# Kernel optimization log

Measured on AMD Instinct MI355X. Metric: run time of the kernel, lower is better.

## Reference

```python
"""Hybrid bidirectional encoder block (Hymba-style parallel head groups).

One layer: RMSNorm -> single combined input projection whose columns are split
between two token mixers that read the same normalised input:
  A) bidirectional HGRN2 gated linear recurrence with state expansion
     (8 heads, key/state dim 128, value dim 128), chunkwise form, one scan per
     direction with separate forget-gate projections and lower bounds;
  B) chunked gMLP spatial gating unit (8 head groups, 128x128 position-mixing
     matrix per group over chunks of 128 positions, full / non-causal).
Group outputs are normalised, concatenated and sent through one output
projection; residual add; RMSNorm + SwiGLU FFN; residual add; Gemma-3n style
per-layer input embedding gated by the residual stream; final RMSNorm.

Inputs:  x (BATCH, SEQ, D_MODEL) f32, p (DEPTH, BATCH, SEQ, 256) f32, weights.
Output:  (BATCH, SEQ, D_MODEL).
"""
import jax, jax.numpy as jnp
from jax import lax

D_MODEL = 2048
BATCH = 2
SEQ = 16384
DEPTH = 1

PLE_DIM = 256
MIX_WIDTH = D_MODEL
HGRN_WIDTH = MIX_WIDTH // 2
SGU_WIDTH = MIX_WIDTH - HGRN_WIDTH
HGRN_HEAD_DIM = 128
HGRN_HEADS = HGRN_WIDTH // HGRN_HEAD_DIM
HGRN_CHUNK = 64
SGU_CHUNK = 128
SGU_HEADS = 8
SGU_HEAD_DIM = SGU_WIDTH // SGU_HEADS
FFN_HIDDEN = -(-(8 * D_MODEL) // (3 * 256)) * 256
IN_COLS = 5 * HGRN_WIDTH + 2 * SGU_WIDTH
EPS = 1e-6


def _rmsnorm(x, g):
    xf = x.astype(jnp.float32)
    y = xf * lax.rsqrt(jnp.mean(xf * xf, axis=-1, keepdims=True) + EPS)
    return (y * g.astype(jnp.float32)).astype(x.dtype)


def _layernorm(x, g, b):
    xf = x.astype(jnp.float32)
    mu = jnp.mean(xf, axis=-1, keepdims=True)
    xc = xf - mu
    y = xc * lax.rsqrt(jnp.mean(xc * xc, axis=-1, keepdims=True) + EPS)
    return (y * g.astype(jnp.float32) + b.astype(jnp.float32)).astype(x.dtype)


def _gla_chunkwise(q, k, v, log_f):
    """S_t = diag(f_t) S_{t-1} + k_t^T v_t ; o_t = q_t S_t (forward order).
    q, k, log_f: (B,H,L,K) f32; v: (B,H,L,V) f32. Returns (B,H,L,V)."""
    B, H, L, K = q.shape
    V = v.shape[-1]
    n = L // HGRN_CHUNK

    def to_chunks(t):
        return t.reshape(B, H, n, HGRN_CHUNK, t.shape[-1]).transpose(2, 0, 1, 3, 4)

    mask = jnp.tril(jnp.ones((HGRN_CHUNK, HGRN_CHUNK), dtype=bool))[:, :, None]

    def step(S, inp):
        qi, ki, vi, gi = inp
        b = jnp.cumsum(gi, axis=2)
        diff = b[:, :, :, None, :] - b[:, :, None, :, :]
        decay = jnp.exp(jnp.where(mask, diff, -jnp.inf))
        scores = jnp.einsum('bhtk,bhsk,bhtsk->bhts', qi, ki, decay)
        o = (jnp.einsum('bhts,bhsv->bhtv', scores, vi)
             + jnp.einsum('bhtk,bhkv->bhtv', qi * jnp.exp(b), S))
        b_last = b[:, :, -1:, :]
        S = (jnp.exp(b_last[:, :, 0, :])[..., None] * S
             + jnp.einsum('bhsk,bhsv->bhkv', ki * jnp.exp(b_last - b), vi))
        return S, o

    S0 = jnp.zeros((B, H, K, V), jnp.float32)
    _, o = lax.scan(step, S0, (to_chunks(q), to_chunks(k), to_chunks(v), to_chunks(log_f)))
    return o.transpose(1, 2, 0, 3, 4).reshape(B, H, L, V)


def _hgrn2_bidir(q_raw, zf, zb, i_raw, g_raw, lb_f, lb_b, onorm_g):
    """Bidirectional HGRN2. Inputs (B,L,HGRN_WIDTH); lb_*: (HGRN_WIDTH,)."""
    B, L, _ = q_raw.shape

    def heads(t):
        return t.astype(jnp.float32).reshape(B, L, HGRN_HEADS, HGRN_HEAD_DIM).transpose(0, 2, 1, 3)

    q = jax.nn.silu(heads(q_raw))
    v = heads(i_raw)

    def gates(z, lb):
        z = heads(z)
        lb = lb.astype(jnp.float32).reshape(HGRN_HEADS, 1, HGRN_HEAD_DIM)
        log_f = jnp.log(lb + (1.0 - lb) * jax.nn.sigmoid(z))
        k = (1.0 - lb) * jax.nn.sigmoid(-z)
        return k, log_f

    k_f, lf_f = gates(zf, lb_f)
    k_b, lf_b = gates(zb, lb_b)
    flip = lambda t: jnp.flip(t, axis=2)
    o_fwd = _gla_chunkwise(q, k_f, v, lf_f)
    o_bwd = flip(_gla_chunkwise(flip(q), flip(k_b), flip(v), flip(lf_b)))
    o = o_fwd + o_bwd
    o = o * lax.rsqrt(jnp.mean(o * o, axis=-1, keepdims=True) + EPS)
    o = o * onorm_g.astype(jnp.float32) * jax.nn.silu(heads(g_raw))
    return o.transpose(0, 2, 1, 3).reshape(B, L, HGRN_WIDTH).astype(q_raw.dtype)


def _sgu(u_raw, v_raw, ln_g, ln_b, w_s, b_s):
    """gMLP spatial gating over chunks of SGU_CHUNK positions, per head group.
    u_raw, v_raw: (B,L,SGU_WIDTH); w_s: (G,P,P); b_s: (G,P)."""
    B, L, _ = u_raw.shape
    u = jax.nn.gelu(u_raw, approximate=False)
    v = _layernorm(jax.nn.gelu(v_raw, approximate=False), ln_g, ln_b)
    vc = v.reshape(B, L // SGU_CHUNK, SGU_CHUNK, SGU_HEADS, SGU_HEAD_DIM)
    mixed = jnp.einsum('gts,bnsgd->bntgd', w_s, vc) + b_s.T[:, :, None]
    return u * mixed.reshape(B, L, SGU_WIDTH)


def setup_inputs(seed: int = 0) -> dict:
    key = jax.random.key(seed)
    ks = jax.random.split(key, 24)
    nrm = lambda k, shape, s: jax.random.normal(k, shape, jnp.float32) * s
    gain = lambda k, shape: 1.0 + nrm(k, shape, 0.02)
    return {
        "x": nrm(ks[0], (BATCH, SEQ, D_MODEL), 1.0),
        "p": nrm(ks[1], (DEPTH, BATCH, SEQ, PLE_DIM), 1.0),
        "norm_mix_g": gain(ks[2], (DEPTH, D_MODEL)),
        "w_in": nrm(ks[3], (DEPTH, D_MODEL, IN_COLS), D_MODEL ** -0.5),
        "lb_fwd_logits": nrm(ks[4], (DEPTH + 1, HGRN_WIDTH), 0.1),
        "lb_bwd_logits": nrm(ks[5], (DEPTH + 1, HGRN_WIDTH), 0.1),
        "hgrn_onorm_g": gain(ks[6], (DEPTH, HGRN_HEAD_DIM)),
        "sgu_ln_g": gain(ks[7], (DEPTH, SGU_WIDTH)),
        "sgu_ln_b": nrm(ks[8], (DEPTH, SGU_WIDTH), 0.02),
        "sgu_w": nrm(ks[9], (DEPTH, SGU_HEADS, SGU_CHUNK, SGU_CHUNK), SGU_CHUNK ** -0.5),
        "sgu_b": gain(ks[10], (DEPTH, SGU_HEADS, SGU_CHUNK)),
        "sgu_onorm_g": gain(ks[11], (DEPTH, SGU_WIDTH)),
        "w_out": nrm(ks[12], (DEPTH, MIX_WIDTH, D_MODEL), MIX_WIDTH ** -0.5),
        "norm_ffn_g": gain(ks[13], (DEPTH, D_MODEL)),
        "w_gate": nrm(ks[14], (DEPTH, D_MODEL, FFN_HIDDEN), D_MODEL ** -0.5),
        "w_up": nrm(ks[15], (DEPTH, D_MODEL, FFN_HIDDEN), D_MODEL ** -0.5),
        "w_down": nrm(ks[16], (DEPTH, FFN_HIDDEN, D_MODEL), FFN_HIDDEN ** -0.5),
        "norm_ple_g": gain(ks[17], (DEPTH, D_MODEL)),
        "w_ple_gate": nrm(ks[18], (DEPTH, D_MODEL, D_MODEL), D_MODEL ** -0.5),
        "w_ple_proj": nrm(ks[19], (DEPTH, PLE_DIM, D_MODEL), PLE_DIM ** -0.5),
        "final_norm_g": gain(ks[20], (D_MODEL,)),
    }


def reference(x, p, norm_mix_g, w_in, lb_fwd_logits, lb_bwd_logits, hgrn_onorm_g,
              sgu_ln_g, sgu_ln_b, sgu_w, sgu_b, sgu_onorm_g, w_out, norm_ffn_g,
              w_gate, w_up, w_down, norm_ple_g, w_ple_gate, w_ple_proj, final_norm_g):
    lb_f_all = jnp.cumsum(jax.nn.softmax(lb_fwd_logits.astype(jnp.float32), axis=0), axis=0)
    lb_b_all = jnp.cumsum(jax.nn.softmax(lb_bwd_logits.astype(jnp.float32), axis=0), axis=0)
    W, S = HGRN_WIDTH, SGU_WIDTH
    split_at = [W, 2 * W, 3 * W, 4 * W, 5 * W, 5 * W + S]
    h = x
    for layer in range(DEPTH):
        xn = _rmsnorm(h, norm_mix_g[layer])
        proj = xn @ w_in[layer]
        q_r, zf, zb, i_r, g_r, u_r, v_r = jnp.split(proj, split_at, axis=-1)
        a = _hgrn2_bidir(q_r, zf, zb, i_r, g_r, lb_f_all[layer], lb_b_all[layer],
                         hgrn_onorm_g[layer])
        s = _sgu(u_r, v_r, sgu_ln_g[layer], sgu_ln_b[layer], sgu_w[layer], sgu_b[layer])
        s = _rmsnorm(s, sgu_onorm_g[layer])
        h = h + jnp.concatenate([a, s], axis=-1) @ w_out[layer]
        hn = _rmsnorm(h, norm_ffn_g[layer])
        h = h + (jax.nn.silu(hn @ w_gate[layer]) * (hn @ w_up[layer])) @ w_down[layer]
        hp = _rmsnorm(h, norm_ple_g[layer])
        h = h + jax.nn.sigmoid(hp @ w_ple_gate[layer]) * (p[layer] @ w_ple_proj[layer])
    return _rmsnorm(h, final_norm_g)
```

## Files before the change

kernel.hip:

```cpp
#include <hip/hip_runtime.h>
#include <hip/hip_cooperative_groups.h>
#include <cstdio>
#include <cstdint>
namespace cg = cooperative_groups;

#ifndef MK_N_LAUNCHES
#define MK_N_LAUNCHES 1
#endif

#define LAS __attribute__((address_space(3)))
typedef unsigned short bf16_t;
typedef short bf16x8 __attribute__((ext_vector_type(8)));
typedef float f32x4 __attribute__((ext_vector_type(4)));
typedef float f32x2 __attribute__((ext_vector_type(2)));
typedef unsigned u32x4 __attribute__((ext_vector_type(4)));
typedef unsigned u32x2 __attribute__((ext_vector_type(2)));

constexpr int BATCH = 2, SEQ = 16384, M = BATCH * SEQ, DM = 2048, INC = 7168, FF = 5632, PLE = 256;
constexpr int NHEAD = 8, NCHUNK = SEQ / 64;
constexpr float EPS = 1e-6f;
constexpr int C_Q = 0, C_ZF = 1024, C_ZB = 2048, C_I = 3072, C_G = 4096, C_U = 5120, C_V = 6144;
constexpr size_t PT_TILE = 8192, PT_SEG = 8 * PT_TILE, PT_CHUNK = 7 * PT_SEG;

constexpr size_t MiB = 1u << 20;
constexpr size_t WS_CTL = 0;
constexpr size_t WS_WIN = 1 * MiB, WS_WOUT = 29 * MiB, WS_WGU = 37 * MiB, WS_WDN = 81 * MiB, WS_WPG = 103 * MiB, WS_WPP = 111 * MiB, WS_SGUW = 112 * MiB;
constexpr size_t WS_PBF = 113 * MiB, WS_DEC = 129 * MiB, WS_PROJ = 133 * MiB, WS_CAT = 581 * MiB, WS_HB = 709 * MiB, WS_SEG = 965 * MiB, WS_CARRY = 981 * MiB, WS_DSEG = 997 * MiB, WS_END = 998 * MiB;
constexpr size_t WS_ACT = WS_PROJ, WS_PP = WS_CAT, WS_S = WS_HB;
constexpr int CT_LBF = 0, CT_LBB = 1024, CT_VSUM = 16384, CT_VSSQ = CT_VSUM + M, CT_SSQ1 = CT_VSSQ + M, CT_SSQ2 = CT_SSQ1 + M, CT_SSQ3 = CT_SSQ2 + M;
static_assert((size_t)(CT_SSQ3 + M) * 4 <= 1 * MiB, "ctl");

constexpr int LDS_BYTES = 147456;
constexpr size_t WS_BAR = 768 * 1024;
constexpr int LDS_BARST = 147200;

typedef __bf16 bf16v2 __attribute__((ext_vector_type(2)));
__device__ __forceinline__ unsigned cvt_pk_bf16(float lo, float hi) { const f32x2 v = {lo, hi}; const bf16v2 r = __builtin_convertvector(v, bf16v2); return __builtin_bit_cast(unsigned, r); }
__device__ __forceinline__ float bf2f(unsigned short h) { return __uint_as_float((unsigned)h << 16); }
__device__ __forceinline__ float bflo(unsigned w) { return __uint_as_float(w << 16); }
__device__ __forceinline__ float bfhi(unsigned w) { return __uint_as_float(w & 0xffff0000u); }
__device__ __forceinline__ float h2f(unsigned short h) { return (float)__builtin_bit_cast(_Float16, h); }
__device__ __forceinline__ unsigned short f2h(float f) { return __builtin_bit_cast(unsigned short, (_Float16)f); }
__device__ __forceinline__ float fsigmoid(float x) { return __builtin_amdgcn_rcpf(1.0f + __expf(-x)); }
__device__ __forceinline__ float fsilu(float x) { return x * fsigmoid(x); }
__device__ __forceinline__ float wave_sum(float v) {
#pragma unroll
    for (int o = 1; o < 64; o <<= 1) v += __shfl_xor(v, o);
    return v;
}
__device__ __forceinline__ void atomic_addf(float* p, float v) { __hip_atomic_fetch_add(p, v, __ATOMIC_RELAXED, __HIP_MEMORY_SCOPE_AGENT); }
__device__ __forceinline__ float gelu1(float v) {
    const float av = __builtin_fabsf(v), t = __builtin_amdgcn_rcpf(av * 0.2316418882f + 1.0f);
    float q = t * 0.5307027145f + (-0.7265760135f); q = q * t + 0.7107068705f; q = q * t + (-0.142248368f); q = q * t + 0.127414796f; q = q * t;
    const float e = __builtin_amdgcn_exp2f((v * v) * (-0.72134752044f));
    const float m = v * (q * e);
    return v < 0.f ? m : v - m;
}

__device__ __forceinline__ int fresh_tid();
typedef _Float16 f16v2 __attribute__((ext_vector_type(2)));
__device__ __forceinline__ f32x2 exp2_pk(f32x2 v) { f32x2 r; r.x = __builtin_amdgcn_exp2f(v.x); r.y = __builtin_amdgcn_exp2f(v.y); return r; }
__device__ __forceinline__ f32x2 rcp_pk(f32x2 v) { f32x2 r; r.x = __builtin_amdgcn_rcpf(v.x); r.y = __builtin_amdgcn_rcpf(v.y); return r; }
__device__ __forceinline__ f32x2 log2_pk(f32x2 v) { f32x2 r; r.x = __builtin_amdgcn_logf(v.x); r.y = __builtin_amdgcn_logf(v.y); return r; }
__device__ __forceinline__ f32x2 sigmoid_pk(f32x2 x) { return rcp_pk(exp2_pk(x * (-1.4426950408889634f)) + 1.0f); }
__device__ __forceinline__ f32x2 silu_pk(f32x2 x) { return x * sigmoid_pk(x); }
__device__ __forceinline__ f32x2 gelu_pk(f32x2 v) {
    const f32x2 av = __builtin_elementwise_abs(v), d = av * 0.2316418882f + 1.0f;
    const f32x2 t = rcp_pk(d);
    f32x2 q = t * 0.5307027145f + (-0.7265760135f); q = q * t + 0.7107068705f; q = q * t + (-0.142248368f); q = q * t + 0.127414796f; q = q * t;
    const f32x2 e = exp2_pk((v * v) * (-0.72134752044f));
    const f32x2 m = v * (q * e), r = v - m;
    f32x2 o; o.x = v.x < 0.f ? m.x : r.x; o.y = v.y < 0.f ? m.y : r.y; return o;
}
__device__ __forceinline__ unsigned cvt_pk_bf16v(f32x2 v) { const bf16v2 r = __builtin_convertvector(v, bf16v2); return __builtin_bit_cast(unsigned, r); }
__device__ __forceinline__ unsigned cvt_pk_f16v(f32x2 v) { const f16v2 r = __builtin_convertvector(v, f16v2); return __builtin_bit_cast(unsigned, r); }
namespace pg8 {
constexpr int BM = 256, BK = 64, HALF = 128, HTB = HALF * BK * 2, STAGE_BYTES = 8 * HTB, NXCD = 8, WGM = 8;
__host__ __device__ __forceinline__ int lds_byte(int r, int c) { const int st = (r >> 4) * 2 + (c >> 5), rr = r & 15, cc = c & 31, ob = rr * 64 + cc * 2; return st * 1024 + (ob ^ (((ob >> 9) & 1) << 5)); }
__host__ __device__ __forceinline__ void stage_rc(int b, int& R, int& C) { const int st = b / 1024, sb = b % 1024, swz = sb ^ (((sb >> 9) & 1) << 5); R = (st >> 1) * 16 + swz / 64; C = (st & 1) * 32 + (swz % 64) / 2; }
__host__ __device__ __forceinline__ int perm32(int rho) { const int n = rho >> 4, i = rho & 15; return 8 * (i >> 2) + 4 * n + (i & 3); }

struct Unit { int pm, pn; };
struct Gemm { const bf16_t* A; const bf16_t* Bt; int M, N, K; };

struct StaticOrder {
    int nM, nN, nwg, G, c;
    __host__ __device__ __forceinline__ void init(int M_, int N_, int G_, int c_) { nM = M_ / BM; nN = N_ / BM; nwg = nM * nN; G = G_; c = c_; }
// ... 407 lines not shown
#pragma unroll
        for (int q = 0; q < 8; ++q) e[q] = *(const LAS unsigned short*)(sp + q * TRP);
        u32x4 o; o.x = e[0] | ((unsigned)e[1] << 16); o.y = e[2] | ((unsigned)e[3] << 16); o.z = e[4] | ((unsigned)e[5] << 16); o.w = e[6] | ((unsigned)e[7] << 16);
        *(u32x4*)(WT + (size_t)(d0 + n) * K + k0 + 8 * c) = o; }
    LDS_WAIT(); asm volatile("" ::: "memory");
}
__device__ __forceinline__ void p0_prologue(Frame& F) {
    PHASE_IDS();
    LAS unsigned char* scr = F.lds + wave * 16384;
    const int gw = F.bid * 8 + wave, NGW = F.G * 8;
    const int gt = F.bid * 512 + tid, NGT = F.G * 512;
    constexpr int I_IN = (DM / 64) * (INC / 64), I_OUT = (DM / 64) * (DM / 64), I_G = (DM / 64) * (FF / 64), I_DN = (FF / 64) * (DM / 64), I_PP = (PLE / 64) * (DM / 64);
    constexpr int NITEMS = I_IN + I_OUT + 2 * I_G + I_DN + I_OUT + I_PP;
    for (int it = gw; it < NITEMS; it += NGW) {
        int r = it;
        if (r < I_IN) { p0_transpose_item(F_w_in, DM, INC, F_WIN, nullptr, 0, scr, r, lane); continue; } r -= I_IN;
        if (r < I_OUT) { p0_transpose_item(F_w_out, DM, DM, F_WOUT, nullptr, 0, scr, r, lane); continue; } r -= I_OUT;
        if (r < I_G) { p0_transpose_item(F_w_gate, DM, FF, F_WGU, F_norm_ffn_g, 1, scr, r, lane); continue; } r -= I_G;
        if (r < I_G) { p0_transpose_item(F_w_up, DM, FF, F_WGU, F_norm_ffn_g, 2, scr, r, lane); continue; } r -= I_G;
        if (r < I_DN) { p0_transpose_item(F_w_down, FF, DM, F_WDN, nullptr, 0, scr, r, lane); continue; } r -= I_DN;
        if (r < I_OUT) { p0_transpose_item(F_w_pg, DM, DM, F_WPG, F_norm_ple_g, 0, scr, r, lane); continue; } r -= I_OUT;
        p0_transpose_item(F_w_pp, PLE, DM, F_WPP, nullptr, 0, scr, r, lane);
    }
    {
        f32x4 gv[8];
#pragma unroll
        for (int j = 0; j < 8; ++j) gv[j] = *((const f32x4*)F_norm_mix_g + lane + 64 * j);
        for (int m = gw; m < M; m += 2 * NGW) {
            const int m2 = (m + NGW < M) ? m + NGW : m;
            const f32x4* xr = (const f32x4*)(F_x + (size_t)m * DM) + lane; const f32x4* xr2 = (const f32x4*)(F_x + (size_t)m2 * DM) + lane;
            f32x4 v[8], v2[8]; float sa = 0.f, sb = 0.f;
#pragma unroll
            for (int j = 0; j < 8; ++j) { v[j] = xr[64 * j]; v2[j] = xr2[64 * j]; }
#pragma unroll
            for (int j = 0; j < 8; ++j) { sa += (v[j][0] * v[j][0] + v[j][1] * v[j][1]) + (v[j][2] * v[j][2] + v[j][3] * v[j][3]); sb += (v2[j][0] * v2[j][0] + v2[j][1] * v2[j][1]) + (v2[j][2] * v2[j][2] + v2[j][3] * v2[j][3]); }
            const float rs = __builtin_amdgcn_rsqf(wave_sum(sa) * (1.0f / DM) + EPS), rs2 = __builtin_amdgcn_rsqf(wave_sum(sb) * (1.0f / DM) + EPS);
            u32x2* o = (u32x2*)(F_HB + (size_t)m * DM) + lane; u32x2* o2 = (u32x2*)(F_HB + (size_t)m2 * DM) + lane;
#pragma unroll
            for (int j = 0; j < 8; ++j) { u32x2 w; w.x = cvt_pk_bf16(v[j][0] * rs * gv[j][0], v[j][1] * rs * gv[j][1]); w.y = cvt_pk_bf16(v[j][2] * rs * gv[j][2], v[j][3] * rs * gv[j][3]); o[64 * j] = w;
                u32x2 w2; w2.x = cvt_pk_bf16(v2[j][0] * rs2 * gv[j][0], v2[j][1] * rs2 * gv[j][1]); w2.y = cvt_pk_bf16(v2[j][2] * rs2 * gv[j][2], v2[j][3] * rs2 * gv[j][3]); o2[64 * j] = w2; }
        }
    }
    for (int i = gt; i < M * PLE / 4; i += NGT) { const f32x4 v = ((const f32x4*)F_p)[i]; u32x2 w; w.x = cvt_pk_bf16(v[0], v[1]); w.y = cvt_pk_bf16(v[2], v[3]); ((u32x2*)F_PBF)[i] = w; }
    for (int i = gt; i < 8 * 128 * 128 / 4; i += NGT) { const f32x4 v = ((const f32x4*)F_sgu_w)[i]; u32x2 w; w.x = cvt_pk_bf16(v[0], v[1]); w.y = cvt_pk_bf16(v[2], v[3]); ((u32x2*)F_SGUW)[i] = w; }
    for (int i = gt; i < 2048; i += NGT) { const float* l = (i < 1024) ? F_lbfl : F_lbbl; const int c = i & 1023; const float a = l[c], b = l[1024 + c], mx = fmaxf(a, b), ea = __expf(a - mx), eb = __expf(b - mx);
        F_ctl[(i < 1024 ? CT_LBF : CT_LBB) + c] = ea / (ea + eb); }
    for (int i = gt; i < 5 * M; i += NGT) F_ctl[CT_VSUM + i] = 0.f;
}

__device__ __forceinline__ bf16x8 ldfrag(const LAS unsigned char* base, int pitch, int row, int kbyte) { return *(const LAS bf16x8*)(base + row * pitch + kbyte); }
#define MFMA16(a, b, c) __builtin_amdgcn_mfma_f32_16x16x32_bf16((b), (a), (c), 0, 0, 0)

constexpr int P128 = 272, P64 = 144;
constexpr int H_QT = 0, H_KT = H_QT + 64 * P128, H_QTB = H_KT + 64 * P128, H_KTB = H_QTB + 64 * P128, H_SS = H_KTB + 64 * P128, H_VT = H_SS + 128 * P128, H_PB = H_VT + 128 * P64, H_TOT = H_PB + 64 * P64, H_RSX = H_TOT + 4096, H_END = H_RSX + 512;
constexpr int H_RAWF = 0, H_RAWB = 16384, H_RAWQ = 32768, H_RAWV = 49152;
static_assert(H_RAWV + 16384 <= H_SS && H_END <= 147200, "raw alias / lds");
static_assert(H_END <= LDS_BYTES, "lds");

__device__ __forceinline__ u32x4 pack8(const float* v) { u32x4 w; w.x = cvt_pk_bf16(v[0], v[1]); w.y = cvt_pk_bf16(v[2], v[3]); w.z = cvt_pk_bf16(v[4], v[5]); w.w = cvt_pk_bf16(v[6], v[7]); return w; }
__device__ __forceinline__ int invperm32(int kk) { return 16 * ((kk >> 2) & 1) + (((kk >> 3) << 2) | (kk & 3)); }
__device__ __forceinline__ unsigned short lds_u16(const LAS unsigned char* p) { return *(const LAS unsigned short*)p; }

constexpr int NSEGC = 16, NSEG = BATCH * NHEAD * (NCHUNK / NSEGC);
constexpr int T_KT = 0, T_DL = 4 * 128 * P64, T_END = T_DL + 2048;
static_assert(T_END <= LDS_BYTES, "s1 lds");
__device__ __forceinline__ void unpack_lf16(const u32x4 (&r)[2], float (&o)[16]) {
#pragma unroll
    for (int q = 0; q < 2; ++q)
#pragma unroll
        for (int e = 0; e < 4; ++e) { o[8 * q + 2 * e] = h2f((unsigned short)(r[q][e] & 0xffffu)) * 1.4426950408889634f; o[8 * q + 2 * e + 1] = h2f((unsigned short)(r[q][e] >> 16)) * 1.4426950408889634f; }
}
__device__ __forceinline__ void hgrn_s1(Frame& F) {
    LAS unsigned char* lds = F.lds;
    PHASE_IDS();
    const int k = tid >> 2, tq = tid & 3, w = wave, fr = lane & 15, fq = lane >> 4;
    const int kr = (k & ~31) + invperm32(k & 31);
    const int lq = lane & ~3;
    u32x4 rlf[2], rlb[2], raf[2], rab[2];
#define S1_LOAD(bh_, cf_, cb_) do { const bf16_t* tf_ = F_PROJ + (size_t)(((bh_) >> 3) * 256 + (cf_)) * PT_CHUNK + ((bh_) & 7) * PT_TILE; const bf16_t* tb_ = F_PROJ + (size_t)(((bh_) >> 3) * 256 + (cb_)) * PT_CHUNK + ((bh_) & 7) * PT_TILE; \
        rlf[0] = *(const u32x4*)(tf_ + 1 * PT_SEG + k * 64 + 16 * tq); rlf[1] = *(const u32x4*)(tf_ + 1 * PT_SEG + k * 64 + 16 * tq + 8); \
        rlb[0] = *(const u32x4*)(tb_ + 2 * PT_SEG + k * 64 + 16 * tq); rlb[1] = *(const u32x4*)(tb_ + 2 * PT_SEG + k * 64 + 16 * tq + 8); \
        raf[0] = *(const u32x4*)(tf_ + 3 * PT_SEG + (16 * w + fr) * 64 + 8 * fq); raf[1] = *(const u32x4*)(tf_ + 3 * PT_SEG + (16 * w + fr) * 64 + 32 + 8 * fq); \
        rab[0] = *(const u32x4*)(tb_ + 3 * PT_SEG + (16 * w + fr) * 64 + 8 * fq); rab[1] = *(const u32x4*)(tb_ + 3 * PT_SEG + (16 * w + fr) * 64 + 32 + 8 * fq); } while (0)
    for (int sg = F.bid; sg < NSEG; sg += F.G) {
        const int bh = sg >> 4, seg = sg & 15;
        f32x4 Rf[4][2], Rb[4][2];
#pragma unroll
        for (int gg = 0; gg < 4; ++gg)
#pragma unroll
            for (int n = 0; n < 2; ++n) { Rf[gg][n] = (f32x4){0.f, 0.f, 0.f, 0.f}; Rb[gg][n] = (f32x4){0.f, 0.f, 0.f, 0.f}; }
        float cumf = 0.f, cumb = 0.f;
        S1_LOAD(bh, NSEGC * seg, NSEGC * seg + NSEGC - 1);
#pragma unroll 1
        for (int i = 0; i < NSEGC; ++i) {
            const int cf = NSEGC * seg + i, cb = NSEGC * seg + NSEGC - 1 - i, par = i & 1;
            float lff[16], lfb[16];
            unpack_lf16(rlf, lff); unpack_lf16(rlb, lfb);
            const bf16x8 a0f = __builtin_bit_cast(bf16x8, raf[0]), a1f = __builtin_bit_cast(bf16x8, raf[1]), a0b = __builtin_bit_cast(bf16x8, rab[0]), a1b = __builtin_bit_cast(bf16x8, rab[1]);
#pragma unroll
            for (int dir = 0; dir < 2; ++dir) {
                bf16_t* Sd = F_S + (size_t)((bh * 2 + dir) * 256 + (dir ? cb : cf)) * 16384 + (size_t)(16 * w + fr) * 128 + 8 * fq;
#pragma unroll
                for (int gg = 0; gg < 4; ++gg) { const f32x4 r0 = dir ? Rb[gg][0] : Rf[gg][0], r1 = dir ? Rb[gg][1] : Rf[gg][1];
                    u32x4 o; o.x = cvt_pk_bf16(r0[0], r0[1]); o.y = cvt_pk_bf16(r0[2], r0[3]); o.z = cvt_pk_bf16(r1[0], r1[1]); o.w = cvt_pk_bf16(r1[2], r1[3]);
                    *(u32x4*)(Sd + 32 * gg) = o; }
            }
            if (i + 1 < NSEGC) S1_LOAD(bh, cf + 1, cb - 1);
            float tf = 0.f, tb = 0.f;
#pragma unroll
            for (int j = 0; j < 16; ++j) { tf += lff[j]; tb += lfb[j]; }
            float offF = 0.f, offB = 0.f, totf = 0.f, totb = 0.f;
#pragma unroll
            for (int q = 0; q < 4; ++q) { const float a = __shfl(tf, lq + q), bb = __shfl(tb, lq + q); totf += a; totb += bb; if (q > tq) offF += a; if (q < tq) offB += bb; }
            float kh[16];
            {
                float run = offF, ep = __builtin_amdgcn_exp2f(run);
#pragma unroll
                for (int j = 15; j >= 0; --j) { run += lff[j]; const float en = __builtin_amdgcn_exp2f(run); kh[j] = ep - en; ep = en; }
                LAS unsigned char* dst = lds + T_KT + (par * 2 + 0) * 128 * P64 + kr * P64 + tq * 32;
                *(LAS u32x4*)dst = pack8(kh); *(LAS u32x4*)(dst + 16) = pack8(kh + 8);
            }
            {
                float run = offB, ep = __builtin_amdgcn_exp2f(run);
#pragma unroll
                for (int j = 0; j < 16; ++j) { run += lfb[j]; const float en = __builtin_amdgcn_exp2f(run); kh[j] = ep - en; ep = en; }
                LAS unsigned char* dst = lds + T_KT + (par * 2 + 1) * 128 * P64 + kr * P64 + tq * 32;
                *(LAS u32x4*)dst = pack8(kh); *(LAS u32x4*)(dst + 16) = pack8(kh + 8);
            }
            LAS float* DL = (LAS float*)(lds + T_DL) + par * 256;
            if (tq == 0) { F_DEC[(size_t)((bh * 2 + 0) * 256 + cf) * 128 + k] = __builtin_amdgcn_exp2f(cumf); DL[k] = __builtin_amdgcn_exp2f(totf); }
            if (tq == 1) { F_DEC[(size_t)((bh * 2 + 1) * 256 + cb) * 128 + k] = __builtin_amdgcn_exp2f(cumb); DL[128 + k] = __builtin_amdgcn_exp2f(totb); }
            cumf += totf; cumb += totb;
            LBAR();
#pragma unroll
            for (int dir = 0; dir < 2; ++dir) {
                const LAS unsigned char* kt = lds + T_KT + (par * 2 + dir) * 128 * P64;
                const bf16x8 a0 = dir ? a0b : a0f, a1 = dir ? a1b : a1f;
#pragma unroll
                for (int gg = 0; gg < 4; ++gg) {
                    f32x4 r0 = dir ? Rb[gg][0] : Rf[gg][0], r1 = dir ? Rb[gg][1] : Rf[gg][1];
                    const f32x4 d0 = *(const LAS f32x4*)(DL + dir * 128 + 32 * gg + 8 * fq), d1 = *(const LAS f32x4*)(DL + dir * 128 + 32 * gg + 8 * fq + 4);
                    r0 = r0 * d0; r1 = r1 * d1;
                    r0 = MFMA16(a0, ldfrag(kt, P64, 32 * gg + fr, fq * 16), r0);
                    r1 = MFMA16(a0, ldfrag(kt, P64, 32 * gg + 16 + fr, fq * 16), r1);
                    r0 = MFMA16(a1, ldfrag(kt, P64, 32 * gg + fr, 64 + fq * 16), r0);
                    r1 = MFMA16(a1, ldfrag(kt, P64, 32 * gg + 16 + fr, 64 + fq * 16), r1);
                    if (dir) { Rb[gg][0] = r0; Rb[gg][1] = r1; } else { Rf[gg][0] = r0; Rf[gg][1] = r1; }
                }
            }
        }
#pragma unroll
        for (int dir = 0; dir < 2; ++dir) {
            bf16_t* Sd = F_SEG + (size_t)((bh * 2 + dir) * 16 + seg) * 16384 + (size_t)(16 * w + fr) * 128 + 8 * fq;
#pragma unroll
            for (int gg = 0; gg < 4; ++gg) { const f32x4 r0 = dir ? Rb[gg][0] : Rf[gg][0], r1 = dir ? Rb[gg][1] : Rf[gg][1];
                u32x4 o; o.x = cvt_pk_bf16(r0[0], r0[1]); o.y = cvt_pk_bf16(r0[2], r0[3]); o.z = cvt_pk_bf16(r1[0], r1[1]); o.w = cvt_pk_bf16(r1[2], r1[3]);
                *(u32x4*)(Sd + 32 * gg) = o; }
        }
        if (tq == 0) F_DSEG[(size_t)((bh * 2 + 0) * 16 + seg) * 128 + k] = __builtin_amdgcn_exp2f(cumf);
        if (tq == 1) F_DSEG[(size_t)((bh * 2 + 1) * 16 + seg) * 128 + k] = __builtin_amdgcn_exp2f(cumb);
        LBAR();
    }
#undef S1_LOAD
}

__device__ __forceinline__ void hgrn_s2(Frame& F) {
    PHASE_IDS();
    for (int e = F.bid * 512 + tid; e < 32 * 4096; e += F.G * 512) {
        const int stream = e >> 12, off = (e & 4095) * 4, dir = stream & 1;
        const bf16_t* Sg = F_SEG + (size_t)stream * 16 * 16384 + off; bf16_t* Cg = F_CARRY + (size_t)stream * 16 * 16384 + off; const float* Dg = F_DSEG + (size_t)stream * 16 * 128 + (off & 127);
        u32x2 loc[16]; f32x4 dd[16];
#pragma unroll
        for (int u = 0; u < 16; ++u) { const int sx = dir ? 15 - u : u; loc[u] = *(const u32x2*)(Sg + (size_t)sx * 16384); dd[u] = *(const f32x4*)(Dg + (size_t)sx * 128); }
        f32x4 run = {0.f, 0.f, 0.f, 0.f};
#pragma unroll
        for (int u = 0; u < 16; ++u) { const int sx = dir ? 15 - u : u;
            u32x2 o; o.x = cvt_pk_bf16(run[0], run[1]); o.y = cvt_pk_bf16(run[2], run[3]); *(u32x2*)(Cg + (size_t)sx * 16384) = o;
            run[0] = dd[u][0] * run[0] + bflo(loc[u].x); run[1] = dd[u][1] * run[1] + bfhi(loc[u].x); run[2] = dd[u][2] * run[2] + bflo(loc[u].y); run[3] = dd[u][3] * run[3] + bfhi(loc[u].y); }
    }
}

__device__ __forceinline__ u32x4 comb8(u32x4 sp, u32x4 cr, f32x4 d0, f32x4 d1) {
    u32x4 o;
    o.x = cvt_pk_bf16(bflo(sp.x) + d0[0] * bflo(cr.x), bfhi(sp.x) + d0[1] * bfhi(cr.x)); o.y = cvt_pk_bf16(bflo(sp.y) + d0[2] * bflo(cr.y), bfhi(sp.y) + d0[3] * bfhi(cr.y));
    o.z = cvt_pk_bf16(bflo(sp.z) + d1[0] * bflo(cr.z), bfhi(sp.z) + d1[1] * bfhi(cr.z)); o.w = cvt_pk_bf16(bflo(sp.w) + d1[2] * bflo(cr.w), bfhi(sp.w) + d1[3] * bfhi(cr.w));
    return o;
}
__device__ __forceinline__ void hgrn_s3(Frame& F) {
    LAS unsigned char* lds = F.lds;
    PHASE_IDS();
    const int k = tid >> 2, tq = tid & 3, w = wave, fr = lane & 15, fq = lane >> 4;
    const int tb = w & 3, half = w >> 2, lq = lane & ~3;
    LAS float* RSX = (LAS float*)(lds + H_RSX);
    const int NL = F.bid < NSEG ? ((NSEG - F.bid + F.G - 1) / F.G) * NSEGC : 0;
    u32x4 rq[2], rlf[2], rlb[2], rv[2], rsf[4], rsb[4], rcf[4], rcb[4]; f32x4 dcf[2], dcb[2];
#define S3_DEC(L_, c_, bh_) const int sg_ = F.bid + ((L_) >> 4) * F.G; const int bh_ = sg_ >> 4, c_ = NSEGC * (sg_ & 15) + ((L_) & 15)
    const int pc8 = tid & 15;
#define S3_LOAD(it) do { S3_DEC(it, c_, bh_); const bf16_t* bp_ = F_PROJ + (size_t)((bh_ >> 3) * 256 + c_) * PT_CHUNK + (bh_ & 7) * PT_TILE; \
        _Pragma("unroll") for (int i_ = 0; i_ < 2; ++i_) { rq[i_] = *(const u32x4*)(bp_ + 0 * PT_SEG + k * 64 + 16 * tq + 8 * i_); rlf[i_] = *(const u32x4*)(bp_ + 1 * PT_SEG + k * 64 + 16 * tq + 8 * i_); rlb[i_] = *(const u32x4*)(bp_ + 2 * PT_SEG + k * 64 + 16 * tq + 8 * i_); \
            rv[i_] = *(const u32x4*)(bp_ + 3 * PT_SEG + (tid + 512 * i_) * 8); } } while (0)
#define S3_LOADS(it) do { S3_DEC(it, c_, bh_); const bf16_t* sf_ = F_S + (size_t)((bh_ * 2 + 0) * 256 + c_) * 16384 + tid * 8; const bf16_t* sb_ = F_S + (size_t)((bh_ * 2 + 1) * 256 + c_) * 16384 + tid * 8; \
        _Pragma("unroll") for (int i_ = 0; i_ < 4; ++i_) { rsf[i_] = *(const u32x4*)(sf_ + i_ * 4096); rsb[i_] = *(const u32x4*)(sb_ + i_ * 4096); } \
        const float* df_ = F_DEC + (size_t)((bh_ * 2 + 0) * 256 + c_) * 128 + pc8 * 8; const float* db_ = F_DEC + (size_t)((bh_ * 2 + 1) * 256 + c_) * 128 + pc8 * 8; \
        dcf[0] = *(const f32x4*)df_; dcf[1] = *(const f32x4*)(df_ + 4); dcb[0] = *(const f32x4*)db_; dcb[1] = *(const f32x4*)(db_ + 4); \
        if ((((it) & 15) == 0)) { const bf16_t* cf_ = F_CARRY + (size_t)((bh_ * 2 + 0) * 16 + (c_ >> 4)) * 16384 + tid * 8; const bf16_t* cb_ = F_CARRY + (size_t)((bh_ * 2 + 1) * 16 + (c_ >> 4)) * 16384 + tid * 8; \
            _Pragma("unroll") for (int i_ = 0; i_ < 4; ++i_) { rcf[i_] = *(const u32x4*)(cf_ + i_ * 4096); rcb[i_] = *(const u32x4*)(cb_ + i_ * 4096); } } } while (0)
    if (NL > 0) { S3_LOAD(0); S3_LOADS(0); }
    f32x4 ogv[2][2];
#pragma unroll
    for (int i = 0; i < 2; ++i) { ogv[i][0] = *(const f32x4*)(F_onorm_g + 64 * half + 32 * i + 8 * fq); ogv[i][1] = *(const f32x4*)(F_onorm_g + 64 * half + 32 * i + 8 * fq + 4); }
    u32x4 po[2]; bf16_t* pop = nullptr;
#pragma unroll 1
    for (int L = 0; L < NL; ++L) {
        S3_DEC(L, c, bh); const int h = bh & 7, b = bh >> 3;
        const size_t row0 = (size_t)b * SEQ + 64 * c;
        const bool has_next = L + 1 < NL;
        if (L > 0) { *(u32x4*)pop = po[0]; *(u32x4*)(pop + 32) = po[1]; }
        float lff[16], lfb[16], qv[16];
        unpack_lf16(rlf, lff); unpack_lf16(rlb, lfb);
#pragma unroll
        for (int q = 0; q < 2; ++q)
#pragma unroll
            for (int e = 0; e < 4; ++e) { qv[8 * q + 2 * e] = bflo(rq[q][e]); qv[8 * q + 2 * e + 1] = bfhi(rq[q][e]); }
#pragma unroll
        for (int i = 0; i < 2; ++i) { const int p = tid + 512 * i, d = p >> 3, c8 = p & 7, dr_ = (d & ~31) + invperm32(d & 31); *(LAS u32x4*)(lds + H_VT + dr_ * P64 + c8 * 16) = rv[i]; }
        if (has_next) S3_LOAD(L + 1);
        float offF = 0.f, offB = 0.f;
        {
            float tf = 0.f, tbw = 0.f;
#pragma unroll
            for (int j = 0; j < 16; ++j) { tf += lff[j]; tbw += lfb[j]; }
#pragma unroll
            for (int q = 0; q < 4; ++q) { const float a_ = __shfl(tf, lq + q), b_ = __shfl(tbw, lq + q); if (q < tq) offF += a_; if (q > tq) offB += b_; }
        }
        {
            float run = offF, rp = __builtin_amdgcn_exp2f(-run);
            float runb = offB, rpb = __builtin_amdgcn_exp2f(-runb);
#pragma unroll
            for (int j = 0; j < 16; ++j) { run += lff[j]; const int t = 16 * tq + j; const float rn = __builtin_amdgcn_exp2f(-run);
                *(LAS bf16_t*)(lds + H_QT + t * P128 + k * 2) = (bf16_t)(cvt_pk_bf16(qv[j] * __builtin_amdgcn_exp2f(run), 0.f) & 0xffff);
                *(LAS bf16_t*)(lds + H_KT + t * P128 + k * 2) = (bf16_t)(cvt_pk_bf16(rn - rp, 0.f) & 0xffff); rp = rn;
                const int jb = 15 - j, tb_ = 16 * tq + jb; runb += lfb[jb]; const float rnb = __builtin_amdgcn_exp2f(-runb);
                *(LAS bf16_t*)(lds + H_QTB + tb_ * P128 + k * 2) = (bf16_t)(cvt_pk_bf16(qv[jb] * __builtin_amdgcn_exp2f(runb), 0.f) & 0xffff);
                *(LAS bf16_t*)(lds + H_KTB + tb_ * P128 + k * 2) = (bf16_t)(cvt_pk_bf16(rnb - rpb, 0.f) & 0xffff); rpb = rnb; }
#pragma unroll
            for (int i = 0; i < 4; ++i) { const int p = tid + 512 * i, r = p >> 4, cc = p & 15, rr = (r & ~31) + invperm32(r & 31); *(LAS u32x4*)(lds + H_SS + rr * P128 + cc * 16) = comb8(rsf[i], rcf[i], dcf[0], dcf[1]); }
        }
        LBAR();
        f32x4 oacc[4];
#pragma unroll
        for (int i = 0; i < 4; ++i) oacc[i] = (f32x4){0.f, 0.f, 0.f, 0.f};
        {
            f32x4 pf[2], pb[2];
#pragma unroll
            for (int i = 0; i < 2; ++i) { pf[i] = (f32x4){0.f, 0.f, 0.f, 0.f}; pb[i] = (f32x4){0.f, 0.f, 0.f, 0.f}; }
#pragma unroll
            for (int ks = 0; ks < 4; ++ks) {
                const bf16x8 a = ldfrag(lds + H_QT, P128, 16 * tb + fr, ks * 64 + fq * 16), ab = ldfrag(lds + H_QTB, P128, 16 * tb + fr, ks * 64 + fq * 16);
#pragma unroll
                for (int i = 0; i < 2; ++i) { pf[i] = MFMA16(a, ldfrag(lds + H_KT, P128, 16 * (2 * half + i) + fr, ks * 64 + fq * 16), pf[i]); pb[i] = MFMA16(ab, ldfrag(lds + H_KTB, P128, 16 * (2 * half + i) + fr, ks * 64 + fq * 16), pb[i]); }
#pragma unroll
                for (int i = 0; i < 4; ++i) oacc[i] = MFMA16(a, ldfrag(lds + H_SS, P128, 16 * (4 * half + i) + fr, ks * 64 + fq * 16), oacc[i]);
            }
            const int t = 16 * tb + fr;
#pragma unroll
            for (int i = 0; i < 2; ++i) { const int s0 = 16 * (2 * half + i) + 4 * fq; float pv[4];
#pragma unroll
                for (int j = 0; j < 4; ++j) { const int s_ = s0 + j; pv[j] = (s_ <= t ? pf[i][j] : 0.f) + (s_ >= t ? pb[i][j] : 0.f); }
                u32x2 o; o.x = cvt_pk_bf16(pv[0], pv[1]); o.y = cvt_pk_bf16(pv[2], pv[3]);
                *(LAS u32x2*)(lds + H_PB + t * P64 + s0 * 2) = o; }
        }
        LBAR();
        u32x4 gw[2];
        {
#pragma unroll
            for (int i = 0; i < 4; ++i) { const int p = tid + 512 * i, r = p >> 4, cc = p & 15, rr = (r & ~31) + invperm32(r & 31); *(LAS u32x4*)(lds + H_SS + rr * P128 + cc * 16) = comb8(rsb[i], rcb[i], dcb[0], dcb[1]); }
            if (has_next) S3_LOADS(L + 1);
            const bf16_t* gp = F_PROJ + (size_t)(b * 256 + c) * PT_CHUNK + 4 * PT_SEG + h * PT_TILE + (16 * tb + fr) * 128 + 64 * half + 8 * fq;
#pragma unroll
            for (int i = 0; i < 2; ++i) gw[i] = *(const u32x4*)(gp + 32 * i);
        }
        LBAR();
#pragma unroll
        for (int ks = 0; ks < 4; ++ks) {
            const bf16x8 ab = ldfrag(lds + H_QTB, P128, 16 * tb + fr, ks * 64 + fq * 16);
#pragma unroll
            for (int i = 0; i < 4; ++i) oacc[i] = MFMA16(ab, ldfrag(lds + H_SS, P128, 16 * (4 * half + i) + fr, ks * 64 + fq * 16), oacc[i]);
        }
#pragma unroll
        for (int ks = 0; ks < 2; ++ks) {
            const bf16x8 a = ldfrag(lds + H_PB, P64, 16 * tb + fr, ks * 64 + fq * 16);
#pragma unroll
            for (int i = 0; i < 4; ++i) oacc[i] = MFMA16(a, ldfrag(lds + H_VT, P64, 16 * (4 * half + i) + fr, ks * 64 + fq * 16), oacc[i]);
        }
        {
            const int t = 16 * tb + fr;
            float ss = 0.f;
#pragma unroll
            for (int i = 0; i < 4; ++i) ss += (oacc[i][0] * oacc[i][0] + oacc[i][1] * oacc[i][1]) + (oacc[i][2] * oacc[i][2] + oacc[i][3] * oacc[i][3]);
            ss += __shfl_xor(ss, 16); ss += __shfl_xor(ss, 32);
            if (fq == 0) RSX[half * 64 + t] = ss;
            LBAR();
            const float rs = __builtin_amdgcn_rsqf((RSX[t] + RSX[64 + t]) * (1.0f / 128.0f) + EPS);
            bf16_t* op = F_CAT + (row0 + t) * DM + h * 128;
#pragma unroll
            for (int i = 0; i < 2; ++i) { const int d = 64 * half + 32 * i + 8 * fq;
                const f32x4 og0 = ogv[i][0], og1 = ogv[i][1]; (void)d;
                const f32x4 e0 = oacc[2 * i], e1 = oacc[2 * i + 1];
                u32x4 o; o.x = cvt_pk_bf16(e0[0] * rs * og0[0] * bflo(gw[i].x), e0[1] * rs * og0[1] * bfhi(gw[i].x));
                o.y = cvt_pk_bf16(e0[2] * rs * og0[2] * bflo(gw[i].y), e0[3] * rs * og0[3] * bfhi(gw[i].y));
                o.z = cvt_pk_bf16(e1[0] * rs * og1[0] * bflo(gw[i].z), e1[1] * rs * og1[1] * bfhi(gw[i].z));
                o.w = cvt_pk_bf16(e1[2] * rs * og1[2] * bflo(gw[i].w), e1[3] * rs * og1[3] * bfhi(gw[i].w));
                po[i] = o; }
            pop = op + 64 * half + 8 * fq;
        }
    }
    if (NL > 0) { *(u32x4*)pop = po[0]; *(u32x4*)(pop + 32) = po[1]; }
#undef S3_LOAD
#undef S3_LOADS
#undef S3_DEC
}

constexpr int G_RAW = 0, G_WL = 32768, G_VT = G_WL + 2 * 128 * P128, G_STAT = G_VT + 128 * P128;
// ... 264 lines not shown
```

Measured before the change: 3.814 ms.

## Recompute forward HGRN state in output pass instead of storing per-chunk states

Phase s1 no longer writes per-chunk forward states and decay vectors to global memory. The output phase instead starts from the segment carry and advances the forward state itself, chunk by chunk, with extra MFMAs using a new K-hat tile and decay vector held in LDS. The aim is to remove the global write and read-back of forward states, at the cost of more LDS (raised to 160 KiB), extra registers for the running state, and more MFMA work per chunk.

```diff
diff --git a/kernel.hip b/kernel.hip
--- a/kernel.hip
+++ b/kernel.hip
@@ -30,9 +30,9 @@
 constexpr int CT_LBF = 0, CT_LBB = 1024, CT_VSUM = 16384, CT_VSSQ = CT_VSUM + M, CT_SSQ1 = CT_VSSQ + M, CT_SSQ2 = CT_SSQ1 + M, CT_SSQ3 = CT_SSQ2 + M;
 static_assert((size_t)(CT_SSQ3 + M) * 4 <= 1 * MiB, "ctl");
 
-constexpr int LDS_BYTES = 147456;
+constexpr int LDS_BYTES = 163840;
 constexpr size_t WS_BAR = 768 * 1024;
-constexpr int LDS_BARST = 147200;
+constexpr int LDS_BARST = 163584;
 
 typedef __bf16 bf16v2 __attribute__((ext_vector_type(2)));
 __device__ __forceinline__ unsigned cvt_pk_bf16(float lo, float hi) { const f32x2 v = {lo, hi}; const bf16v2 r = __builtin_convertvector(v, bf16v2); return __builtin_bit_cast(unsigned, r); }
@@ -546,9 +546,9 @@
 #define MFMA16(a, b, c) __builtin_amdgcn_mfma_f32_16x16x32_bf16((b), (a), (c), 0, 0, 0)
 
 constexpr int P128 = 272, P64 = 144;
-constexpr int H_QT = 0, H_KT = H_QT + 64 * P128, H_QTB = H_KT + 64 * P128, H_KTB = H_QTB + 64 * P128, H_SS = H_KTB + 64 * P128, H_VT = H_SS + 128 * P128, H_PB = H_VT + 128 * P64, H_TOT = H_PB + 64 * P64, H_RSX = H_TOT + 4096, H_END = H_RSX + 512;
+constexpr int H_QT = 0, H_KT = H_QT + 64 * P128, H_QTB = H_KT + 64 * P128, H_KTB = H_QTB + 64 * P128, H_SS = H_KTB + 64 * P128, H_VT = H_SS + 128 * P128, H_PB = H_VT + 128 * P64, H_TOT = H_PB + 64 * P64, H_RSX = H_TOT + 4096, H_KTH = H_RSX + 512, H_DLF = H_KTH + 128 * P64, H_END = H_DLF + 512;
 constexpr int H_RAWF = 0, H_RAWB = 16384, H_RAWQ = 32768, H_RAWV = 49152;
-static_assert(H_RAWV + 16384 <= H_SS && H_END <= 147200, "raw alias / lds");
+static_assert(H_RAWV + 16384 <= H_SS && H_END <= LDS_BARST, "raw alias / lds");
 static_assert(H_END <= LDS_BYTES, "lds");
 
 __device__ __forceinline__ u32x4 pack8(const float* v) { u32x4 w; w.x = cvt_pk_bf16(v[0], v[1]); w.y = cvt_pk_bf16(v[2], v[3]); w.z = cvt_pk_bf16(v[4], v[5]); w.w = cvt_pk_bf16(v[6], v[7]); return w; }
@@ -592,7 +592,7 @@
             unpack_lf16(rlf, lff); unpack_lf16(rlb, lfb);
             const bf16x8 a0f = __builtin_bit_cast(bf16x8, raf[0]), a1f = __builtin_bit_cast(bf16x8, raf[1]), a0b = __builtin_bit_cast(bf16x8, rab[0]), a1b = __builtin_bit_cast(bf16x8, rab[1]);
 #pragma unroll
-            for (int dir = 0; dir < 2; ++dir) {
+            for (int dir = 1; dir < 2; ++dir) {
                 bf16_t* Sd = F_S + (size_t)((bh * 2 + dir) * 256 + (dir ? cb : cf)) * 16384 + (size_t)(16 * w + fr) * 128 + 8 * fq;
 #pragma unroll
                 for (int gg = 0; gg < 4; ++gg) { const f32x4 r0 = dir ? Rb[gg][0] : Rf[gg][0], r1 = dir ? Rb[gg][1] : Rf[gg][1];
@@ -622,7 +622,7 @@
                 *(LAS u32x4*)dst = pack8(kh); *(LAS u32x4*)(dst + 16) = pack8(kh + 8);
             }
             LAS float* DL = (LAS float*)(lds + T_DL) + par * 256;
-            if (tq == 0) { F_DEC[(size_t)((bh * 2 + 0) * 256 + cf) * 128 + k] = __builtin_amdgcn_exp2f(cumf); DL[k] = __builtin_amdgcn_exp2f(totf); }
+            if (tq == 0) { DL[k] = __builtin_amdgcn_exp2f(totf); }
             if (tq == 1) { F_DEC[(size_t)((bh * 2 + 1) * 256 + cb) * 128 + k] = __builtin_amdgcn_exp2f(cumb); DL[128 + k] = __builtin_amdgcn_exp2f(totb); }
             cumf += totf; cumb += totb;
             LBAR();
@@ -687,18 +687,20 @@
     const int tb = w & 3, half = w >> 2, lq = lane & ~3;
     LAS float* RSX = (LAS float*)(lds + H_RSX);
     const int NL = F.bid < NSEG ? ((NSEG - F.bid + F.G - 1) / F.G) * NSEGC : 0;
-    u32x4 rq[2], rlf[2], rlb[2], rv[2], rsf[4], rsb[4], rcf[4], rcb[4]; f32x4 dcf[2], dcb[2];
+    u32x4 rq[2], rlf[2], rlb[2], rv[2], rsb[4], rcb[4]; f32x4 dcb[2];
+    f32x4 Rf[4][2];
+    const int kr = (k & ~31) + invperm32(k & 31), rrw = ((16 * w + fr) & ~31) + invperm32((16 * w + fr) & 31);
 #define S3_DEC(L_, c_, bh_) const int sg_ = F.bid + ((L_) >> 4) * F.G; const int bh_ = sg_ >> 4, c_ = NSEGC * (sg_ & 15) + ((L_) & 15)
     const int pc8 = tid & 15;
 #define S3_LOAD(it) do { S3_DEC(it, c_, bh_); const bf16_t* bp_ = F_PROJ + (size_t)((bh_ >> 3) * 256 + c_) * PT_CHUNK + (bh_ & 7) * PT_TILE; \
         _Pragma("unroll") for (int i_ = 0; i_ < 2; ++i_) { rq[i_] = *(const u32x4*)(bp_ + 0 * PT_SEG + k * 64 + 16 * tq + 8 * i_); rlf[i_] = *(const u32x4*)(bp_ + 1 * PT_SEG + k * 64 + 16 * tq + 8 * i_); rlb[i_] = *(const u32x4*)(bp_ + 2 * PT_SEG + k * 64 + 16 * tq + 8 * i_); \
             rv[i_] = *(const u32x4*)(bp_ + 3 * PT_SEG + (tid + 512 * i_) * 8); } } while (0)
-#define S3_LOADS(it) do { S3_DEC(it, c_, bh_); const bf16_t* sf_ = F_S + (size_t)((bh_ * 2 + 0) * 256 + c_) * 16384 + tid * 8; const bf16_t* sb_ = F_S + (size_t)((bh_ * 2 + 1) * 256 + c_) * 16384 + tid * 8; \
-        _Pragma("unroll") for (int i_ = 0; i_ < 4; ++i_) { rsf[i_] = *(const u32x4*)(sf_ + i_ * 4096); rsb[i_] = *(const u32x4*)(sb_ + i_ * 4096); } \
-        const float* df_ = F_DEC + (size_t)((bh_ * 2 + 0) * 256 + c_) * 128 + pc8 * 8; const float* db_ = F_DEC + (size_t)((bh_ * 2 + 1) * 256 + c_) * 128 + pc8 * 8; \
-        dcf[0] = *(const f32x4*)df_; dcf[1] = *(const f32x4*)(df_ + 4); dcb[0] = *(const f32x4*)db_; dcb[1] = *(const f32x4*)(db_ + 4); \
-        if ((((it) & 15) == 0)) { const bf16_t* cf_ = F_CARRY + (size_t)((bh_ * 2 + 0) * 16 + (c_ >> 4)) * 16384 + tid * 8; const bf16_t* cb_ = F_CARRY + (size_t)((bh_ * 2 + 1) * 16 + (c_ >> 4)) * 16384 + tid * 8; \
-            _Pragma("unroll") for (int i_ = 0; i_ < 4; ++i_) { rcf[i_] = *(const u32x4*)(cf_ + i_ * 4096); rcb[i_] = *(const u32x4*)(cb_ + i_ * 4096); } } } while (0)
+#define S3_LOADS(it) do { S3_DEC(it, c_, bh_); const bf16_t* sb_ = F_S + (size_t)((bh_ * 2 + 1) * 256 + c_) * 16384 + tid * 8; \
+        _Pragma("unroll") for (int i_ = 0; i_ < 4; ++i_) { rsb[i_] = *(const u32x4*)(sb_ + i_ * 4096); } \
+        const float* db_ = F_DEC + (size_t)((bh_ * 2 + 1) * 256 + c_) * 128 + pc8 * 8; \
+        dcb[0] = *(const f32x4*)db_; dcb[1] = *(const f32x4*)(db_ + 4); \
+        if ((((it) & 15) == 0)) { const bf16_t* cb_ = F_CARRY + (size_t)((bh_ * 2 + 1) * 16 + (c_ >> 4)) * 16384 + tid * 8; \
+            _Pragma("unroll") for (int i_ = 0; i_ < 4; ++i_) { rcb[i_] = *(const u32x4*)(cb_ + i_ * 4096); } } } while (0)
     if (NL > 0) { S3_LOAD(0); S3_LOADS(0); }
     f32x4 ogv[2][2];
 #pragma unroll
@@ -710,6 +712,11 @@
         const size_t row0 = (size_t)b * SEQ + 64 * c;
         const bool has_next = L + 1 < NL;
         if (L > 0) { *(u32x4*)pop = po[0]; *(u32x4*)(pop + 32) = po[1]; }
+        if ((L & 15) == 0) {
+            const bf16_t* cp = F_CARRY + (size_t)((bh * 2 + 0) * 16 + (c >> 4)) * 16384 + (size_t)(16 * w + fr) * 128 + 8 * fq;
+#pragma unroll
+            for (int gg = 0; gg < 4; ++gg) { const u32x4 cw = *(const u32x4*)(cp + 32 * gg); Rf[gg][0] = (f32x4){bflo(cw.x), bfhi(cw.x), bflo(cw.y), bfhi(cw.y)}; Rf[gg][1] = (f32x4){bflo(cw.z), bfhi(cw.z), bflo(cw.w), bfhi(cw.w)}; }
+        }
         float lff[16], lfb[16], qv[16];
         unpack_lf16(rlf, lff); unpack_lf16(rlb, lfb);
 #pragma unroll
@@ -719,13 +726,25 @@
 #pragma unroll
         for (int i = 0; i < 2; ++i) { const int p = tid + 512 * i, d = p >> 3, c8 = p & 7, dr_ = (d & ~31) + invperm32(d & 31); *(LAS u32x4*)(lds + H_VT + dr_ * P64 + c8 * 16) = rv[i]; }
         if (has_next) S3_LOAD(L + 1);
-        float offF = 0.f, offB = 0.f;
+        float offF = 0.f, offB = 0.f, offFs = 0.f, totf = 0.f;
         {
             float tf = 0.f, tbw = 0.f;
 #pragma unroll
             for (int j = 0; j < 16; ++j) { tf += lff[j]; tbw += lfb[j]; }
 #pragma unroll
-            for (int q = 0; q < 4; ++q) { const float a_ = __shfl(tf, lq + q), b_ = __shfl(tbw, lq + q); if (q < tq) offF += a_; if (q > tq) offB += b_; }
+            for (int q = 0; q < 4; ++q) { const float a_ = __shfl(tf, lq + q), b_ = __shfl(tbw, lq + q); totf += a_; if (q < tq) offF += a_; if (q > tq) { offB += b_; offFs += a_; } }
+        }
+        {
+            float kh[16]; float run = offFs, ep = __builtin_amdgcn_exp2f(run);
+#pragma unroll
+            for (int j = 15; j >= 0; --j) { run += lff[j]; const float en = __builtin_amdgcn_exp2f(run); kh[j] = ep - en; ep = en; }
+            LAS unsigned char* dst = lds + H_KTH + kr * P64 + tq * 32;
+            *(LAS u32x4*)dst = pack8(kh); *(LAS u32x4*)(dst + 16) = pack8(kh + 8);
+            if (tq == 0) ((LAS float*)(lds + H_DLF))[k] = __builtin_amdgcn_exp2f(totf);
+#pragma unroll
+            for (int gg = 0; gg < 4; ++gg) { const f32x4 r0 = Rf[gg][0], r1 = Rf[gg][1];
+                u32x4 o; o.x = cvt_pk_bf16(r0[0], r0[1]); o.y = cvt_pk_bf16(r0[2], r0[3]); o.z = cvt_pk_bf16(r1[0], r1[1]); o.w = cvt_pk_bf16(r1[2], r1[3]);
+                *(LAS u32x4*)(lds + H_SS + rrw * P128 + (32 * gg + 8 * fq) * 2) = o; }
         }
         {
             float run = offF, rp = __builtin_amdgcn_exp2f(-run);
@@ -737,8 +756,6 @@
                 const int jb = 15 - j, tb_ = 16 * tq + jb; runb += lfb[jb]; const float rnb = __builtin_amdgcn_exp2f(-runb);
                 *(LAS bf16_t*)(lds + H_QTB + tb_ * P128 + k * 2) = (bf16_t)(cvt_pk_bf16(qv[jb] * __builtin_amdgcn_exp2f(runb), 0.f) & 0xffff);
                 *(LAS bf16_t*)(lds + H_KTB + tb_ * P128 + k * 2) = (bf16_t)(cvt_pk_bf16(rnb - rpb, 0.f) & 0xffff); rpb = rnb; }
-#pragma unroll
-            for (int i = 0; i < 4; ++i) { const int p = tid + 512 * i, r = p >> 4, cc = p & 15, rr = (r & ~31) + invperm32(r & 31); *(LAS u32x4*)(lds + H_SS + rr * P128 + cc * 16) = comb8(rsf[i], rcf[i], dcf[0], dcf[1]); }
         }
         LBAR();
         f32x4 oacc[4];
@@ -763,6 +780,21 @@
                 for (int j = 0; j < 4; ++j) { const int s_ = s0 + j; pv[j] = (s_ <= t ? pf[i][j] : 0.f) + (s_ >= t ? pb[i][j] : 0.f); }
                 u32x2 o; o.x = cvt_pk_bf16(pv[0], pv[1]); o.y = cvt_pk_bf16(pv[2], pv[3]);
                 *(LAS u32x2*)(lds + H_PB + t * P64 + s0 * 2) = o; }
+        }
+        {
+            const bf16x8 a0 = ldfrag(lds + H_VT, P64, rrw, fq * 16), a1 = ldfrag(lds + H_VT, P64, rrw, 64 + fq * 16);
+            const LAS float* DLF = (const LAS float*)(lds + H_DLF);
+#pragma unroll
+            for (int gg = 0; gg < 4; ++gg) {
+                f32x4 r0 = Rf[gg][0], r1 = Rf[gg][1];
+                const f32x4 d0 = *(const LAS f32x4*)(DLF + 32 * gg + 8 * fq), d1 = *(const LAS f32x4*)(DLF + 32 * gg + 8 * fq + 4);
+                r0 = r0 * d0; r1 = r1 * d1;
+                r0 = MFMA16(a0, ldfrag(lds + H_KTH, P64, 32 * gg + fr, fq * 16), r0);
+                r1 = MFMA16(a0, ldfrag(lds + H_KTH, P64, 32 * gg + 16 + fr, fq * 16), r1);
+                r0 = MFMA16(a1, ldfrag(lds + H_KTH, P64, 32 * gg + fr, 64 + fq * 16), r0);
+                r1 = MFMA16(a1, ldfrag(lds + H_KTH, P64, 32 * gg + 16 + fr, 64 + fq * 16), r1);
+                Rf[gg][0] = r0; Rf[gg][1] = r1;
+            }
         }
         LBAR();
         u32x4 gw[2];
```

Measured after the change: 3.794 ms. Within noise of the previous version (-0.5%).
